# Performance work log

Hardware: AMD Instinct MI355X
Metric: run time of the kernel (lower is better)

The kernel has to match this reference:

```python
"""One inference step of a 1-layer hybrid streaming encoder (Griffin-style parallel branches).

Each layer: RMSNorm -> one combined input projection whose columns are split among
  (a) stick-breaking attention (8 heads x 64, no softmax, no positional encoding, strictly causal per frame)
  (b) short gated convolution mixer (512 channels: y = B * conv3(C * x_in), causal depthwise width 3)
  (c) two per-channel sigmoid branch gates (D_MODEL wide each);
each branch is projected to D_MODEL, merged by its gate, then one output projection; residual add;
RMSNorm -> squared-ReLU MLP (4*D_MODEL); residual add; per-layer input embedding p[i] projected to
D_MODEL and gated by sigmoid of a projection of the RMSNormed residual; residual add. Final RMSNorm.

Inputs:
  x_prompt (BATCH, SEQ, D_MODEL), x_sample (DEC_BATCH, DEC_SEQ, D_MODEL)
  p_prompt (DEPTH, BATCH, SEQ, 256), p_sample (DEPTH, DEC_BATCH, DEC_SEQ, 256)
  cache_k, cache_v (DEPTH, DEC_BATCH, PAST_LEN, N_HEADS, HEAD_DIM)  K/V rows of the cached frames
  cache_conv (DEPTH, DEC_BATCH, CONV_K-1, CONV_WIDTH)              last conv input rows
Output tuple:
  (y_prompt (BATCH, SEQ, D_MODEL),
   y_sample (DEC_BATCH, DEC_SEQ, D_MODEL),
   k_prompt (DEPTH, BATCH, SEQ, N_HEADS, HEAD_DIM), v_prompt (same),
   conv_prompt (DEPTH, BATCH, CONV_K-1, CONV_WIDTH),
   k_sample (DEPTH, DEC_BATCH, DEC_SEQ, N_HEADS, HEAD_DIM), v_sample (same),
   conv_sample (DEPTH, DEC_BATCH, CONV_K-1, CONV_WIDTH))
"""
import math
import jax, jax.numpy as jnp
from jax import lax
import numpy as np

D_MODEL = 1024
BATCH = 4
SEQ = 8192
DEPTH = 1
DEC_BATCH = 32
DEC_SEQ = 32
PAST_LEN = 2048

N_HEADS = 8
HEAD_DIM = 64
SB_WIDTH = N_HEADS * HEAD_DIM
CONV_WIDTH = 512
CONV_K = 3
PLE_DIM = 256
D_FF = 4 * D_MODEL
Q_BLOCK = 128
EPS = 1e-6
SPLITS = tuple(int(s) for s in np.cumsum([SB_WIDTH, SB_WIDTH, SB_WIDTH, CONV_WIDTH, CONV_WIDTH, CONV_WIDTH, D_MODEL]))
N_PROJ = 3 * SB_WIDTH + 3 * CONV_WIDTH + 2 * D_MODEL


def rmsnorm(x, g):
    xf = x.astype(jnp.float32)
    y = xf * lax.rsqrt(jnp.mean(xf * xf, axis=-1, keepdims=True) + EPS)
    return y.astype(x.dtype) * g


def stick_breaking(q, k, v, q_pos, k_pos):
    """q (B,Tq,H,D), k/v (B,Tk,H,D), q_pos (Tq,), k_pos (Tk,). Strictly causal (s < t).
    A[t,s] = beta[t,s] * prod_{s<j<t} (1 - beta[t,j]), in log space."""
    scale = 1.0 / math.sqrt(HEAD_DIM)
    z = jnp.einsum('bqhd,bkhd->bhqk', q.astype(jnp.float32), k.astype(jnp.float32)) * scale
    mask = k_pos[None, :] < q_pos[:, None]
    log_1m = jnp.where(mask, jax.nn.log_sigmoid(-z), 0.0)
    tail = lax.cumsum(log_1m, axis=3, reverse=True) - log_1m
    a = jnp.where(mask, jnp.exp(jax.nn.log_sigmoid(z) + tail), 0.0)
    out = jnp.einsum('bhqk,bkhd->bqhd', a, v.astype(jnp.float32))
    return out.astype(v.dtype)


def sb_prompt(q, k, v):
    """Sweep 128-query blocks over the whole prompt; keys are all prompt frames (masked)."""
    b, t, h, d = q.shape
    nb = t // Q_BLOCK
    qb = q.reshape(b, nb, Q_BLOCK, h, d).swapaxes(0, 1)
    pos = jnp.arange(t, dtype=jnp.int32).reshape(nb, Q_BLOCK)
    kpos = jnp.arange(t, dtype=jnp.int32)
    out = lax.map(lambda a: stick_breaking(a[0], k, v, a[1], kpos), (qb, pos))
    return out.swapaxes(0, 1).reshape(b, t, h, d)


def causal_conv(u, buf, w):
    """Depthwise causal conv of width CONV_K. u (B,T,C), buf (B,CONV_K-1,C), w (CONV_K,C)."""
    t = u.shape[1]
    up = jnp.concatenate([buf, u], axis=1)
    y = sum(w[j] * up[:, j:j + t] for j in range(CONV_K))
    return y, up[:, -(CONV_K - 1):]


def layer(x, p, attend, conv_buf, g_mix, w_in, conv_w, w_attn_out, w_conv_out, w_o,
          g_ffn, w_up, w_down, g_ple, w_ple_gate, w_ple):
    b, t, _ = x.shape
    h = rmsnorm(x, g_mix)
    proj = h @ w_in
    q, k, v, cb, cc, cx, ga, gc = jnp.split(proj, SPLITS, axis=-1)
    q = q.reshape(b, t, N_HEADS, HEAD_DIM)
    k = k.reshape(b, t, N_HEADS, HEAD_DIM)
    v = v.reshape(b, t, N_HEADS, HEAD_DIM)
    y_attn = attend(q, k, v).reshape(b, t, SB_WIDTH) @ w_attn_out
    conv_out, new_buf = causal_conv(cc * cx, conv_buf, conv_w)
    y_conv = (cb * conv_out) @ w_conv_out
    merged = jax.nn.sigmoid(ga) * y_attn + jax.nn.sigmoid(gc) * y_conv
    x = x + merged @ w_o
    f = jnp.square(jax.nn.relu(rmsnorm(x, g_ffn) @ w_up)) @ w_down
    x = x + f
    x = x + jax.nn.sigmoid(rmsnorm(x, g_ple) @ w_ple_gate) * (p @ w_ple)
    return x, k, v, new_buf


def setup_inputs(seed: int = 0) -> dict:
    key = jax.random.key(seed)
    ks = jax.random.split(key, 24)
    f32 = jnp.float32
    n = lambda k, shape, s: jax.random.normal(k, shape, f32) * s
    return {
        "x_prompt": n(ks[0], (BATCH, SEQ, D_MODEL), 1.0),
        "x_sample": n(ks[1], (DEC_BATCH, DEC_SEQ, D_MODEL), 1.0),
        "p_prompt": n(ks[2], (DEPTH, BATCH, SEQ, PLE_DIM), 1.0),
        "p_sample": n(ks[3], (DEPTH, DEC_BATCH, DEC_SEQ, PLE_DIM), 1.0),
        "cache_k": n(ks[4], (DEPTH, DEC_BATCH, PAST_LEN, N_HEADS, HEAD_DIM), 1.0),
        "cache_v": n(ks[5], (DEPTH, DEC_BATCH, PAST_LEN, N_HEADS, HEAD_DIM), 1.0),
        "cache_conv": n(ks[6], (DEPTH, DEC_BATCH, CONV_K - 1, CONV_WIDTH), 1.0),
        "g_mix": 1.0 + n(ks[7], (DEPTH, D_MODEL), 0.02),
        "w_in": n(ks[8], (DEPTH, D_MODEL, N_PROJ), D_MODEL ** -0.5),
        "conv_w": n(ks[9], (DEPTH, CONV_K, CONV_WIDTH), CONV_K ** -0.5),
        "w_attn_out": n(ks[10], (DEPTH, SB_WIDTH, D_MODEL), SB_WIDTH ** -0.5),
        "w_conv_out": n(ks[11], (DEPTH, CONV_WIDTH, D_MODEL), CONV_WIDTH ** -0.5),
        "w_o": n(ks[12], (DEPTH, D_MODEL, D_MODEL), D_MODEL ** -0.5),
        "g_ffn": 1.0 + n(ks[13], (DEPTH, D_MODEL), 0.02),
        "w_up": n(ks[14], (DEPTH, D_MODEL, D_FF), D_MODEL ** -0.5),
        "w_down": n(ks[15], (DEPTH, D_FF, D_MODEL), D_FF ** -0.5),
        "g_ple": 1.0 + n(ks[16], (DEPTH, D_MODEL), 0.02),
        "w_ple_gate": n(ks[17], (DEPTH, D_MODEL, D_MODEL), D_MODEL ** -0.5),
        "w_ple": n(ks[18], (DEPTH, PLE_DIM, D_MODEL), PLE_DIM ** -0.5),
        "g_final": 1.0 + n(ks[19], (D_MODEL,), 0.02),
    }


def reference(x_prompt, x_sample, p_prompt, p_sample, cache_k, cache_v, cache_conv,
              g_mix, w_in, conv_w, w_attn_out, w_conv_out, w_o,
              g_ffn, w_up, w_down, g_ple, w_ple_gate, w_ple, g_final):
    xp, xs = x_prompt, x_sample
    kp_l, vp_l, cp_l, ks_l, vs_l, cs_l = [], [], [], [], [], []
    for i in range(DEPTH):
        w = (g_mix[i], w_in[i], conv_w[i], w_attn_out[i], w_conv_out[i], w_o[i],
             g_ffn[i], w_up[i], w_down[i], g_ple[i], w_ple_gate[i], w_ple[i])
        buf0 = jnp.zeros((xp.shape[0], CONV_K - 1, CONV_WIDTH), xp.dtype)
        xp, kp, vp, cp = layer(xp, p_prompt[i], sb_prompt, buf0, *w)
        ck, cv = cache_k[i], cache_v[i]
        past = ck.shape[1]

        def sb_sample(q, k, v, ck=ck, cv=cv, past=past):
            t = q.shape[1]
            kk = jnp.concatenate([ck, k], axis=1)
            vv = jnp.concatenate([cv, v], axis=1)
            q_pos = past + jnp.arange(t, dtype=jnp.int32)
            k_pos = jnp.arange(past + t, dtype=jnp.int32)
            return stick_breaking(q, kk, vv, q_pos, k_pos)

        xs, ks_, vs_, cs = layer(xs, p_sample[i], sb_sample, cache_conv[i], *w)
        kp_l.append(kp); vp_l.append(vp); cp_l.append(cp)
        ks_l.append(ks_); vs_l.append(vs_); cs_l.append(cs)
    y_prompt = rmsnorm(xp, g_final)
    y_sample = rmsnorm(xs, g_final)
    return (y_prompt, y_sample,
            jnp.stack(kp_l), jnp.stack(vp_l), jnp.stack(cp_l),
            jnp.stack(ks_l), jnp.stack(vs_l), jnp.stack(cs_l))
```

## Files before the change

kernel.hip:

```cpp
#include <hip/hip_runtime.h>
#include <hip/hip_cooperative_groups.h>
#include <cstdio>
#include <cstdint>
namespace cg = cooperative_groups;

#define DI __device__ __forceinline__
typedef unsigned short bf16_t;
typedef short bf16x8 __attribute__((ext_vector_type(8)));
typedef float f32x4 __attribute__((ext_vector_type(4)));
typedef float f32x2 __attribute__((ext_vector_type(2)));
typedef float f32x16 __attribute__((ext_vector_type(16)));
typedef unsigned u32x4 __attribute__((ext_vector_type(4)));
typedef unsigned u32x2 __attribute__((ext_vector_type(2)));
typedef __bf16 bf16v2 __attribute__((ext_vector_type(2)));

constexpr int D = 1024, NPROJ = 5120, MP = 32768, MS = 1024, M = MP + MS, SEQ = 8192, DSEQ = 32, PAST = 2048;
constexpr int NH = 8, HD = 64, SBW = 512, CW = 512, PLE = 256, DFF = 4096, P4W = 4096;
constexpr float EPS = 1e-6f;
constexpr size_t O_Y = 0, O_KP = (size_t)M * D, O_VP = O_KP + (size_t)MP * SBW, O_CP = O_VP + (size_t)MP * SBW,
                 O_KS = O_CP + 4 * 2 * CW, O_VS = O_KS + (size_t)MS * SBW, O_CS = O_VS + (size_t)MS * SBW;
constexpr size_t W_IN = 0, W_AO = W_IN + (size_t)NPROJ * D * 2, W_CO = W_AO + (size_t)D * SBW * 2, W_O = W_CO + (size_t)D * CW * 2,
                 W_UP = W_O + (size_t)D * D * 2, W_DN = W_UP + (size_t)DFF * D * 2, W_PG = W_DN + (size_t)D * DFF * 2,
                 W_PL = W_PG + (size_t)D * D * 2, W_RS0 = W_PL + (size_t)D * PLE * 2, W_SS = W_RS0 + (size_t)M * 4,
                 W_PB = W_SS + (size_t)3 * M * 4, W_RA = W_PB + (size_t)M * PLE * 2, W_RB = W_RA + (size_t)M * D * 2,
// ... 1 lines not shown

struct Params {
  const float *x_p, *x_s, *p_p, *p_s, *cache_k, *cache_v, *cache_conv;
  const float *g_mix, *w_in, *conv_w, *w_ao, *w_co, *w_o, *g_ffn, *w_up, *w_dn, *g_ple, *w_pg, *w_pl, *g_final;
  float* out; unsigned char* ws;
};

extern __shared__ __attribute__((aligned(16))) unsigned char dyn_lds[];

DI unsigned pk2(float lo, float hi) { f32x2 f = {lo, hi}; bf16v2 b = __builtin_convertvector(f, bf16v2); return __builtin_bit_cast(unsigned, b); }
DI float bf2f(unsigned h16) { return __uint_as_float(h16 << 16); }
DI float bflo(unsigned u) { return __uint_as_float(u << 16); }
DI float bfhi(unsigned u) { return __uint_as_float(u & 0xffff0000u); }
DI bf16x8 cvt8(f32x4 a, f32x4 b) { u32x4 u = {pk2(a.x, a.y), pk2(a.z, a.w), pk2(b.x, b.y), pk2(b.z, b.w)}; return __builtin_bit_cast(bf16x8, u); }
DI float sigmoidf_(float v) { return 1.f / (1.f + __expf(-v)); }
DI float wave_sum(float v) {
#pragma unroll
  for (int o = 1; o < 64; o <<= 1) v += __shfl_xor(v, o);
  return v;
}

constexpr int BM = 256, BK = 64, HALF = 128, NXCD = 8, WGM = 8, HT = HALF * BK, SHM_B = 8 * HT * 2;
DI int lds_byte(int r, int c) { int st = (r >> 4) * 2 + (c >> 5), rr = r & 15, cc = c & 31, ob = rr * 64 + cc * 2; return st * 1024 + (ob ^ (((ob >> 9) & 1) << 5)); }
DI void stage_rc(int b, int& R, int& C) { int st = b / 1024, sb = b % 1024, swz = sb ^ (((sb >> 9) & 1) << 5); R = (st >> 1) * 16 + swz / 64; C = (st & 1) * 32 + (swz % 64) / 2; }

DI bool tile_order(int i, int G, int c, int nM, int nN, int& pm, int& pn) {
  const int nwg = nM * nN; const long L = (long)i * G + c; if (L >= nwg) return false;
  int wgid = (int)L; { const int q = nwg / NXCD, r = nwg % NXCD, xcd = wgid % NXCD, off = wgid / NXCD; wgid = (xcd < r ? xcd * (q + 1) : r * (q + 1) + (xcd - r) * q) + off; }
  const int nig = WGM * nN, gid = wgid / nig, fm = gid * WGM, gsz = (nM - fm) < WGM ? (nM - fm) : WGM;
  pm = fm + ((wgid % nig) % gsz); pn = (wgid % nig) / gsz; return true;
}

typedef f32x4 acc_t[2][2][4][2];
DI void gemm_kloop(const bf16_t* __restrict__ A, const bf16_t* __restrict__ Bt, const int K, const int brow, const int bcol, acc_t& acc, const int ld) {
  bf16_t* shm = (bf16_t*)dyn_lds;
  int tid = threadIdx.x; asm volatile("" : "+v"(tid));
#define SA(b, h) (shm + ((b) * 2 + (h)) * HT)
#define SB(b, h) (shm + (4 + (b) * 2 + (h)) * HT)
#define STAGE(P, BASE, br, kt) do { const char* _ub = (const char*)(BASE) + ((size_t)(br) * ld + (size_t)(kt) * BK) * 2; \
    __builtin_amdgcn_global_load_lds((const unsigned*)(_ub + voff0), (unsigned*)((char*)(P) + wbase), 16, 0, 0); \
    __builtin_amdgcn_global_load_lds((const unsigned*)(_ub + voff1), (unsigned*)((char*)(P) + wbase + 8192), 16, 0, 0); } while (0)
#define LDA(dst, b, h) for (int m = 0; m < 4; ++m) for (int k = 0; k < 2; ++k) \
    dst[m][k] = *reinterpret_cast<const bf16x8*>((char*)SA(b, h) + lds_byte(wr * 64 + m * 16 + fr, k * 32 + fq * 8))
#define LDB(dst, b, h) for (int n = 0; n < 2; ++n) for (int k = 0; k < 2; ++k) \
    dst[n][k] = *reinterpret_cast<const bf16x8*>((char*)SB(b, h) + lds_byte(wc * 32 + n * 16 + fr, k * 32 + fq * 8))
#define MMA(ai, bj, At_, Bt_) do { __builtin_amdgcn_s_setprio(1); \
    for (int m = 0; m < 4; ++m) for (int n = 0; n < 2; ++n) for (int k = 0; k < 2; ++k) \
      acc[ai][bj][m][n] = __builtin_amdgcn_mfma_f32_16x16x32_bf16(Bt_[n][k], At_[m][k], acc[ai][bj][m][n], 0, 0, 0); \
    __builtin_amdgcn_s_setprio(0); } while (0)
#define WAIT_V(n) asm volatile("s_waitcnt vmcnt(" #n ")" ::: "memory")
#define WAIT_L(n) asm volatile("s_waitcnt lgkmcnt(" #n ")" ::: "memory")
#define BAR __builtin_amdgcn_s_barrier()
#define SCHED __builtin_amdgcn_sched_barrier(0)
  const int wid = tid >> 6, lane = tid & 63, wr = wid >> 2, wc = wid & 3, fr = lane & 15, fq = lane >> 4;
  bf16x8 At[4][2], B0[2][2], B1[2][2];
  const int nt = K / BK;
  const int wbase = __builtin_amdgcn_readfirstlane((tid & ~63) * 16);
  unsigned voff0, voff1;
  { int r_, c_; stage_rc(tid * 16, r_, c_); voff0 = (unsigned)(r_ * ld + c_) * 2u; stage_rc(tid * 16 + 8192, r_, c_); voff1 = (unsigned)(r_ * ld + c_) * 2u; }
  STAGE(SB(0, 0), Bt, bcol, 0); STAGE(SA(0, 0), A, brow, 0);
  STAGE(SB(0, 1), Bt, bcol + HALF, 0); STAGE(SA(0, 1), A, brow + HALF, 0);
  if (wr == 1) BAR;
  WAIT_V(4); BAR;
  STAGE(SB(1, 0), Bt, bcol, 1); STAGE(SA(1, 0), A, brow, 1); STAGE(SB(1, 1), Bt, bcol + HALF, 1);
  WAIT_V(6); BAR;
  for (int t = 0; t < nt - 2; t += 2) {
    LDB(B0, 0, 0); SCHED; LDA(At, 0, 0); STAGE(SA(1, 1), A, brow + HALF, t + 1);
    WAIT_L(8); BAR; WAIT_L(0); MMA(0, 0, At, B0); BAR; SCHED;
    LDB(B1, 0, 1); STAGE(SB(0, 0), Bt, bcol, t + 2);
    BAR; WAIT_L(0); MMA(0, 1, At, B1); BAR;
    LDA(At, 0, 1); STAGE(SA(0, 0), A, brow, t + 2);
    BAR; WAIT_L(0); MMA(1, 0, At, B0); BAR; SCHED;
    STAGE(SB(0, 1), Bt, bcol + HALF, t + 2);
    WAIT_V(6); BAR; MMA(1, 1, At, B1); BAR;
    LDB(B0, 1, 0); SCHED; LDA(At, 1, 0); STAGE(SA(0, 1), A, brow + HALF, t + 2);
    WAIT_L(8); BAR; WAIT_L(0); MMA(0, 0, At, B0); BAR; SCHED;
    LDB(B1, 1, 1); STAGE(SB(1, 0), Bt, bcol, t + 3);
    BAR; WAIT_L(0); MMA(0, 1, At, B1); BAR;
    LDA(At, 1, 1); STAGE(SA(1, 0), A, brow, t + 3);
    BAR; WAIT_L(0); MMA(1, 0, At, B0); BAR; SCHED;
    STAGE(SB(1, 1), Bt, bcol + HALF, t + 3);
    WAIT_V(6); BAR; MMA(1, 1, At, B1); BAR;
  }
  { LDB(B0, 0, 0); LDA(At, 0, 0); STAGE(SA(1, 1), A, brow + HALF, nt - 1);
    BAR; WAIT_L(0); MMA(0, 0, At, B0); BAR;
    LDB(B1, 0, 1); BAR; WAIT_L(0); MMA(0, 1, At, B1); BAR;
    LDA(At, 0, 1); WAIT_V(4); BAR; WAIT_L(0); MMA(1, 0, At, B0); MMA(1, 1, At, B1); BAR; }
  { LDB(B0, 1, 0); LDA(At, 1, 0); WAIT_V(2); BAR; WAIT_L(0); MMA(0, 0, At, B0); BAR;
    LDB(B1, 1, 1); WAIT_V(0); BAR; WAIT_L(0); MMA(0, 1, At, B1); BAR;
    LDA(At, 1, 1); BAR; WAIT_L(0); MMA(1, 0, At, B0); MMA(1, 1, At, B1); BAR; }
  if (wr == 0) BAR;
}
template <class F>
DI void epi_call(acc_t& acc, const int brow, const int bcol, const F& f) {
  int tid2 = threadIdx.x, brow2 = brow, bcol2 = bcol;
  asm volatile("" : "+v"(tid2), "+s"(brow2), "+s"(bcol2));
  const int wid2 = tid2 >> 6, lane2 = tid2 & 63;
  f(acc, brow2, bcol2, wid2 >> 2, wid2 & 3, lane2 & 15, lane2 >> 4);
}
template <class Epi>
DI void gemm_tile(const bf16_t* __restrict__ A, const bf16_t* __restrict__ Bt, const int K, const int brow, const int bcol, const Epi& epi) {
  acc_t acc = {};
  gemm_kloop(A, Bt, K, brow, bcol, acc, K);
  epi_call(acc, brow, bcol, epi);
}

template <class Epi>
DI void gemm_phase(const bf16_t* A, const bf16_t* Bt, int Mrows, int N, int K, const Epi& epi) {
  const int nM = Mrows / BM, nN = N / BM;
  for (int i = 0;; ++i) {
    int pm, pn; if (!tile_order(i, gridDim.x, blockIdx.x, nM, nN, pm, pn)) break;
    gemm_tile(A, Bt, K, pm * BM, pn * BM, epi);
  }
}

DI void st_bf16x4(bf16_t* p, f32x4 v) { u32x2 u = {pk2(v.x, v.y), pk2(v.z, v.w)}; *(u32x2*)p = u; }
DI f32x4 ld_bf16x4(const bf16_t* p) { u32x2 u = *(const u32x2*)p; f32x4 v = {bflo(u.x), bfhi(u.x), bflo(u.y), bfhi(u.y)}; return v; }

#define EPI_ROWS for (int ai = 0; ai < 2; ++ai) for (int m = 0; m < 4; ++m)
#define EPI_COLS for (int bj = 0; bj < 2; ++bj) for (int n = 0; n < 2; ++n)
#define EPI_BJ for (int bj = 0; bj < 2; ++bj)
#define EPI_ROW (brow + ai * HALF + wr * 64 + m * 16 + fr)
#define EPI_COL (bcol + bj * HALF + wc * 32 + n * 16 + fq * 4)
#define EPI_COL8 (bcol + bj * HALF + wc * 32 + fq * 8)
DI void st_bf16x8(bf16_t* p, f32x4 a, f32x4 b) { u32x4 u = {pk2(a.x, a.y), pk2(a.z, a.w), pk2(b.x, b.y), pk2(b.z, b.w)}; *(u32x4*)p = u; }
DI void unpack8(const u32x4 u, f32x4& a, f32x4& b) { a = (f32x4){bflo(u.x), bfhi(u.x), bflo(u.y), bfhi(u.y)}; b = (f32x4){bflo(u.z), bfhi(u.z), bflo(u.w), bfhi(u.w)}; }

struct EpiIn {
  const float* rs0; bf16_t* proj4; float* out;
  DI void operator()(const acc_t& acc, int brow, int bcol, int wr, int wc, int fr, int fq) const {
    float rr[2][4];
#pragma unroll
    EPI_ROWS rr[ai][m] = rs0[EPI_ROW];
    if (bcol >= 512 && bcol < 1536) {
#pragma unroll
      EPI_ROWS { const int row = EPI_ROW; const float r = rr[ai][m];
#pragma unroll
        EPI_COLS { const int col = EPI_COL; f32x4 v = acc[ai][bj][m][n] * r;
          const int isv = bcol >= 1024; const int c = col - (isv ? 1024 : 512);
          float* dst = (row < MP) ? out + (isv ? O_VP : O_KP) + (size_t)row * SBW + c : out + (isv ? O_VS : O_KS) + (size_t)(row - MP) * SBW + c;
          *(f32x4*)dst = v; } }
    } else if (bcol < 2048) {
      const float sc = (bcol < 512) ? 0.18033688011112042f   : 1.f; const int sh = (bcol < 512) ? 0 : 1024;
#pragma unroll
      EPI_ROWS { const int row = EPI_ROW; const float r = rr[ai][m] * sc;
#pragma unroll
// ... 177 lines not shown
      vf[q] = __builtin_bit_cast(bf16x8, v); } } while (0)
  attn_load(k0p, v0p, i, half, kr, vr);
  ATTN_CVT();
  for (int it = 0; it < nblk; ++it) {
    { const int itn = (it + 1 < nblk) ? it + 1 : it;
      attn_load(k1p - (size_t)itn * 32 * SBW, v1p - (size_t)itn * 32 * SBW, i, half, kr, vr); }
    __builtin_amdgcn_sched_barrier(0);
    f32x16 sacc = {};
#pragma unroll
    for (int s = 0; s < 4; ++s) sacc = MFMA32(kf[s], qf[s], sacc);
    float a[16];
    if (it == 0) attn_weights<true>(sacc, i, half, C, a); else attn_weights<false>(sacc, i, half, C, a);
#pragma unroll
    for (int s = 0; s < 2; ++s) {
      u32x4 pu = {pk2(a[8 * s], a[8 * s + 1]), pk2(a[8 * s + 2], a[8 * s + 3]), pk2(a[8 * s + 4], a[8 * s + 5]), pk2(a[8 * s + 6], a[8 * s + 7])};
      const bf16x8 pf = __builtin_bit_cast(bf16x8, pu);
      o0 = MFMA32(vf[2 * s], pf, o0);
      o1 = MFMA32(vf[2 * s + 1], pf, o1); }
    if (__all(C == 0.f)) break;
    __builtin_amdgcn_sched_barrier(0);
    ATTN_CVT();
  }
  bf16_t* op = attn + (size_t)(qtok0 + i) * SBW + h * HD + 4 * half;
#pragma unroll
  for (int g = 0; g < 4; ++g) {
    f32x4 a0 = {o0[4 * g], o0[4 * g + 1], o0[4 * g + 2], o0[4 * g + 3]}; st_bf16x4(op + 8 * g, a0);
    f32x4 a1 = {o1[4 * g], o1[4 * g + 1], o1[4 * g + 2], o1[4 * g + 3]}; st_bf16x4(op + 32 + 8 * g, a1); }
}

DI void conv_items(const Params& p) {
  const bf16_t* proj4 = (const bf16_t*)(p.ws + W_RC);
  bf16_t* convg = (bf16_t*)(p.ws + W_RB) + (size_t)M * SBW;
  const int total = (M / 8) * (CW / 8);
  for (int idx = blockIdx.x * blockDim.x + threadIdx.x; idx < total; idx += gridDim.x * blockDim.x) {
    const int tok0 = (idx >> 6) * 8, c0 = (idx & 63) * 8;
    int b, t0, T; const float* buf; float* nb;
    if (tok0 < MP) { b = tok0 >> 13; t0 = tok0 & (SEQ - 1); T = SEQ; buf = nullptr; nb = p.out + O_CP + (size_t)b * 2 * CW; }
    else { const int s = tok0 - MP; b = s >> 5; t0 = s & (DSEQ - 1); T = DSEQ; buf = p.cache_conv + (size_t)b * 2 * CW; nb = p.out + O_CS + (size_t)b * 2 * CW; }
    const bf16_t* row = proj4 + (size_t)tok0 * P4W + c0;
    u32x4 ur[10], cr[8];
#pragma unroll
    for (int j = 0; j < 8; ++j) { ur[j + 2] = *(const u32x4*)(row + (size_t)j * P4W + 1024); cr[j] = *(const u32x4*)(row + (size_t)j * P4W + 512); }
    float w0[8], w1[8], w2[8];
#pragma unroll
    for (int e = 0; e < 8; ++e) { w0[e] = p.conv_w[c0 + e]; w1[e] = p.conv_w[CW + c0 + e]; w2[e] = p.conv_w[2 * CW + c0 + e]; }
    float um2[8], um1[8];
    if (t0 > 0) { const u32x4 x2 = *(const u32x4*)(row - 2 * (size_t)P4W + 1024), x1 = *(const u32x4*)(row - (size_t)P4W + 1024);
#pragma unroll
      for (int e = 0; e < 4; ++e) { um2[2 * e] = bflo(x2[e]); um2[2 * e + 1] = bfhi(x2[e]); um1[2 * e] = bflo(x1[e]); um1[2 * e + 1] = bfhi(x1[e]); } }
    else {
#pragma unroll
      for (int e = 0; e < 8; ++e) { um2[e] = buf ? buf[c0 + e] : 0.f; um1[e] = buf ? buf[CW + c0 + e] : 0.f; } }
#pragma unroll
    for (int j = 0; j < 8; ++j) {
      float u0[8], cbv[8], o[8];
#pragma unroll
      for (int e = 0; e < 4; ++e) { u0[2 * e] = bflo(ur[j + 2][e]); u0[2 * e + 1] = bfhi(ur[j + 2][e]); cbv[2 * e] = bflo(cr[j][e]); cbv[2 * e + 1] = bfhi(cr[j][e]); }
#pragma unroll
      for (int e = 0; e < 8; ++e) o[e] = cbv[e] * (w0[e] * um2[e] + w1[e] * um1[e] + w2[e] * u0[e]);
      u32x4 ov = {pk2(o[0], o[1]), pk2(o[2], o[3]), pk2(o[4], o[5]), pk2(o[6], o[7])};
      *(u32x4*)(convg + (size_t)(tok0 + j) * CW + c0) = ov;
      if (t0 + j >= T - 2) { float* d = nb + (size_t)(t0 + j - (T - 2)) * CW + c0;
#pragma unroll
        for (int e = 0; e < 8; ++e) d[e] = u0[e]; }
#pragma unroll
      for (int e = 0; e < 8; ++e) { um2[e] = um1[e]; um1[e] = u0[e]; }
    }
// ... 32 lines not shown
    if ((++sp & 255u) == 0u) { if (xb_ld(&bar[XB_TMO])) break; if (sp > XB_SPIN_CAP) { atomicAdd(&bar[XB_TMO], 1u); break; } }
  }
  nloc = mine > 0u ? mine : 1u; nx = cnt > 0u ? cnt : 1u;
}
DI void xcd_barrier(const XcdBarrier& b) {
  asm volatile("s_waitcnt vmcnt(0)" ::: "memory");
  __syncthreads();
  if (threadIdx.x == 0) {
    unsigned* bar = b.bar;
    __builtin_amdgcn_s_waitcnt(0);
    unsigned nloc = b.st[0], nx = b.st[1];
    if (nloc == 0u) { xcd_barrier_complete(bar, b.x, nloc, nx); b.st[0] = nloc; b.st[1] = nx; }
    const unsigned old = xb_add(&bar[XB_XSUB(b.x)], 1u);
    const unsigned gen = old / nloc;
    if (old + 1u == (gen + 1u) * nloc) {
      __builtin_amdgcn_fence(__ATOMIC_RELEASE, "agent");
      asm volatile("s_waitcnt vmcnt(0)" ::: "memory");
      const unsigned og = xb_add(&bar[XB_TOP], 1u);
      const unsigned tg = og / nx;
      if (og + 1u == (tg + 1u) * nx) xb_add(&bar[XB_TOPGEN], 1u);
      else XB_SPIN(xb_ld(&bar[XB_TOPGEN]) == tg, bar);
      __builtin_amdgcn_fence(__ATOMIC_ACQUIRE, "agent");
      xb_add(&bar[XB_XGEN(b.x)], 1u);
      asm volatile("s_waitcnt vmcnt(0)" ::: "memory");
    } else {
      XB_SPIN(xb_ld(&bar[XB_XGEN(b.x)]) == gen, bar);
      __builtin_amdgcn_fence(__ATOMIC_ACQUIRE, "agent");
      asm volatile("s_waitcnt vmcnt(0)" ::: "memory");
    }
  }
  __syncthreads();
}

__global__ void __launch_bounds__(512, 2) fwd_megakernel(Params p) {
  cg::grid_group grid = cg::this_grid();
  const int NGW = gridDim.x * 8, NT = gridDim.x * blockDim.x;
#define PHASE_IDS int tid_ = threadIdx.x; asm volatile("" : "+v"(tid_)); const int lane = tid_ & 63, wave = tid_ >> 6, gw = blockIdx.x * 8 + wave, gtid = blockIdx.x * 512 + tid_; (void)lane; (void)wave; (void)gw; (void)gtid;
  unsigned char* ws = p.ws;
  bf16_t *wInT = (bf16_t*)(ws + W_IN), *wAoT = (bf16_t*)(ws + W_AO), *wCoT = (bf16_t*)(ws + W_CO), *wOT = (bf16_t*)(ws + W_O),
         *wUpT = (bf16_t*)(ws + W_UP), *wDnT = (bf16_t*)(ws + W_DN), *wPgT = (bf16_t*)(ws + W_PG), *wPlT = (bf16_t*)(ws + W_PL);
  float* rs0 = (float*)(ws + W_RS0); float* ss = (float*)(ws + W_SS);
  bf16_t* PE = (bf16_t*)(ws + W_PE);
  bf16_t *pb = (bf16_t*)(ws + W_PB), *RA = (bf16_t*)(ws + W_RA), *RB = (bf16_t*)(ws + W_RB), *RC = (bf16_t*)(ws + W_RC);
  float* y = p.out + O_Y;
  constexpr int I0 = (D / 64) * (NPROJ / 32), I1 = (SBW / 64) * (D / 32), I2 = I1, I3 = (D / 64) * (D / 32), I4 = (D / 64) * (DFF / 32),
                  I5 = (DFF / 64) * (D / 32), I6 = I3, I7 = (PLE / 64) * (D / 32), NI = I0 + I1 + I2 + I3 + I4 + I5 + I6 + I7;
  __shared__ uint4 xb_words;
  if (threadIdx.x == 0) xb_words = make_uint4(0u, 0u, 0u, 0u);
  __syncthreads();
  const XcdBarrier xb = xcd_barrier_post((unsigned*)(ws + W_BAR), (volatile LAS unsigned*)&xb_words);

  {
    PHASE_IDS
    float* scr = (float*)dyn_lds + wave * (64 * 33);
    for (int it = gw; it < I0 + I1 + I2 + I7; it += NGW) {
      int r = it;
      if (r < I0) { transpose_item<true>(p.w_in, p.g_mix, D, NPROJ, wInT, scr, r, lane); continue; } r -= I0;
      if (r < I1) { transpose_item<false>(p.w_ao, nullptr, SBW, D, wAoT, scr, r, lane); continue; } r -= I1;
      if (r < I2) { transpose_item<false>(p.w_co, nullptr, CW, D, wCoT, scr, r, lane); continue; } r -= I2;
      transpose_item<false>(p.w_pl, nullptr, PLE, D, wPlT, scr, r, lane);
    }
    for (int row0 = gw * 4; row0 < M; row0 += NGW * 4) {
      f32x4 v[4][4];
#pragma unroll
      for (int q = 0; q < 4; ++q) { const int row = row0 + q;
        const float* xr = (row < MP) ? p.x_p + (size_t)row * D : p.x_s + (size_t)(row - MP) * D;
        const f32x4* x4 = (const f32x4*)xr + lane;
#pragma unroll
        for (int j = 0; j < 4; ++j) v[q][j] = x4[64 * j]; }
#pragma unroll
      for (int q = 0; q < 4; ++q) { const int row = row0 + q; float sq = 0.f;
#pragma unroll
        for (int j = 0; j < 4; ++j) sq += (v[q][j].x * v[q][j].x + v[q][j].y * v[q][j].y) + (v[q][j].z * v[q][j].z + v[q][j].w * v[q][j].w);
        sq = wave_sum(sq);
        if (lane == 0) rs0[row] = rsqrtf(sq * (1.f / D) + EPS);
        u32x2* o8 = (u32x2*)(RA + (size_t)row * D) + lane;
#pragma unroll
        for (int j = 0; j < 4; ++j) { u32x2 o = {pk2(v[q][j].x, v[q][j].y), pk2(v[q][j].z, v[q][j].w)}; o8[64 * j] = o; } }
    }
    for (int idx0 = gtid; idx0 < M * PLE / 4; idx0 += NT * 4) {
      f32x4 v[4];
#pragma unroll
      for (int q = 0; q < 4; ++q) { const int idx = idx0 + q * NT; if (idx < M * PLE / 4) { const size_t e = (size_t)idx * 4;
          v[q] = *(const f32x4*)((e < (size_t)MP * PLE) ? p.p_p + e : p.p_s + (e - (size_t)MP * PLE)); } }
#pragma unroll
      for (int q = 0; q < 4; ++q) { const int idx = idx0 + q * NT; if (idx < M * PLE / 4) st_bf16x4(pb + (size_t)idx * 4, v[q]); }
    }
    for (int idx = gtid; idx < 3 * M; idx += NT) ss[idx] = 0.f;
  }
  if (p.ws == nullptr) grid.sync();
  xcd_barrier(xb);
  { EpiIn e{rs0, RC, p.out}; gemm_phase(RA, wInT, M, NPROJ, D, e); }
  { const int G = gridDim.x, ntl = (M / BM) * (NPROJ / BM), rem = ntl % G, c = blockIdx.x;
    const int nidle = (rem == 0) ? G : G - rem, q = (rem == 0) ? c : c - rem;
    if (q >= 0) { EpiPe e{PE};
      for (int t = q; t < (M / BM) * (D / BM); t += nidle) gemm_tile(pb, wPlT, PLE, (t >> 2) * BM, (t & 3) * BM, e); } }
  xcd_barrier(xb);
  { PHASE_IDS
    constexpr int NU = (MP / 32 / 8) * NH;
    const int upb = (NU + gridDim.x - 1) / gridDim.x;
    for (int j = 0; j < upb; ++j) { const int u = blockIdx.x * upb + j; if (u >= NU) break;
      const int bh = u >> 5, g = u & 31; attn_task(p, (bh >> 3) * (SEQ / 32) + g * 8 + wave, bh & 7, lane); }
    for (int sb = 0; sb < MS / DSEQ; ++sb) if ((sb * 8 + (sb & 7)) % gridDim.x == blockIdx.x) attn_task(p, MP / 32 + sb, wave, lane); }
  conv_items(p);
  xcd_barrier(xb);
  {
    const int nM = M / BM, nN = D / BM;
    for (int i = 0;; ++i) { int pm, pn; if (!tile_order(i, gridDim.x, blockIdx.x, nM, nN, pm, pn)) break;
      acc_t acc = {};
      gemm_kloop(RB, wAoT, SBW, pm * BM, pn * BM, acc, SBW);
      { EpiGate<false> e{RC, 2048, nullptr}; epi_call(acc, pm * BM, pn * BM, e); }
      gemm_kloop(RB + (size_t)M * SBW, wCoT, CW, pm * BM, pn * BM, acc, CW);
      { EpiGate<true> e{RC, 3072, RA}; epi_call(acc, pm * BM, pn * BM, e); } }
    { const int G = gridDim.x, rem = (nM * nN) % G, c = blockIdx.x; const int nidle = (rem == 0) ? G : G - rem, q = (rem == 0) ? c : c - rem;
      if (q >= 0) { PHASE_IDS
        float* scr = (float*)dyn_lds + wave * (64 * 33);
        for (int it = q * 8 + wave; it < I3 + I4; it += nidle * 8) {
          if (it < I3) transpose_item<false>(p.w_o, nullptr, D, D, wOT, scr, it, lane);
          else transpose_item<false>(p.w_up, p.g_ffn, D, DFF, wUpT, scr, it - I3, lane); } } }
  }
  xcd_barrier(xb);
  { EpiRes<0> e{p.x_p, p.x_s, nullptr, RB, ss, nullptr, nullptr}; gemm_phase(RA, wOT, M, D, D, e); }
  xcd_barrier(xb);
  { EpiUp e{ss, RC}; gemm_phase(RB, wUpT, M, DFF, D, e); }
  { const int G = gridDim.x, rem = ((M / BM) * (DFF / BM)) % G, c = blockIdx.x; const int nidle = (rem == 0) ? G : G - rem, q = (rem == 0) ? c : c - rem;
    if (q >= 0) { PHASE_IDS
      float* scr = (float*)dyn_lds + wave * (64 * 33);
      for (int it = q * 8 + wave; it < I5 + I6; it += nidle * 8) {
        if (it < I5) transpose_item<false>(p.w_dn, nullptr, DFF, D, wDnT, scr, it, lane);
        else transpose_item<false>(p.w_pg, p.g_ple, D, D, wPgT, scr, it - I5, lane); } } }
  xcd_barrier(xb);
  { EpiRes<1> e{nullptr, nullptr, RB, RA, ss + M, nullptr, nullptr}; gemm_phase(RC, wDnT, MP, D, DFF, e); }
  { float* part = (float*)(ws + W_PB);
    for (int j = blockIdx.x; j < (MS / BM) * (D / BM) * 4; j += gridDim.x) { const int pm = j >> 4, pn = (j >> 2) & 3, kq = j & 3;
      acc_t acc = {};
      gemm_kloop(RC + (size_t)MP * DFF + kq * (DFF / 4), wDnT + kq * (DFF / 4), DFF / 4, pm * BM, pn * BM, acc, DFF);
      EpiPartial e{part + (size_t)kq * MS * D}; epi_call(acc, pm * BM, pn * BM, e); } }
  xcd_barrier(xb);
  { PHASE_IDS
    const float* part = (const float*)(ws + W_PB);
    for (int r = gw; r < MS; r += NGW) { const int row = MP + r; float sq = 0.f;
#pragma unroll
      for (int j = 0; j < 4; ++j) { const int col = j * 256 + lane * 4;
        f32x4 v = ld_bf16x4(RB + (size_t)row * D + col);
#pragma unroll
        for (int kq = 0; kq < 4; ++kq) v += *(const f32x4*)(part + ((size_t)kq * MS + r) * D + col);
        st_bf16x4(RA + (size_t)row * D + col, v); sq += (v.x * v.x + v.y * v.y) + (v.z * v.z + v.w * v.w); }
      sq = wave_sum(sq);
      if (lane == 0) ss[M + row] = sq; } }
  xcd_barrier(xb);
  { EpiRes<2> e{nullptr, nullptr, RA, RC, ss + 2 * M, ss + M, PE}; gemm_phase(RA, wPgT, M, D, D, e); }
  xcd_barrier(xb);
  { PHASE_IDS
  for (int idx0 = gtid; idx0 < M * (D / 8); idx0 += NT * 4) {
    u32x4 xv[4]; float rv[4];
#pragma unroll
    for (int q = 0; q < 4; ++q) { const int idx = idx0 + q * NT; if (idx < M * (D / 8)) { const int row = idx >> 7, c = (idx & 127) * 8;
        xv[q] = *(const u32x4*)(RC + (size_t)row * D + c); rv[q] = ss[2 * M + row]; } }
#pragma unroll
    for (int q = 0; q < 4; ++q) { const int idx = idx0 + q * NT; if (idx < M * (D / 8)) { const int row = idx >> 7, c = (idx & 127) * 8;
        const float r = rsqrtf(rv[q] * (1.f / D) + EPS); f32x4 a0, a1; unpack8(xv[q], a0, a1);
        const f32x4 g0 = *(const f32x4*)(p.g_final + c), g1 = *(const f32x4*)(p.g_final + c + 4);
        *(f32x4*)(y + (size_t)row * D + c) = a0 * r * g0; *(f32x4*)(y + (size_t)row * D + c + 4) = a1 * r * g1; } }
  } }
}

extern "C" void kernel_launch(void* const* d_in, const int* in_sizes, int n_in, void* d_out, int out_size, void* d_ws, size_t ws_size, hipStream_t stream) {
  static int grid_blocks = 0;
  if (grid_blocks == 0) {
    if (ws_size < W_END) { fprintf(stderr, "kernel_launch: workspace too small (%zu < %zu)\n", ws_size, (size_t)W_END); grid_blocks = -1; return; }
    int dev = 0, cus = 0, per_cu = 0;
    hipGetDevice(&dev);
    hipDeviceGetAttribute(&cus, hipDeviceAttributeMultiprocessorCount, dev);
    hipFuncSetAttribute((const void*)fwd_megakernel, hipFuncAttributeMaxDynamicSharedMemorySize, SHM_B);
    hipOccupancyMaxActiveBlocksPerMultiprocessor(&per_cu, (const void*)fwd_megakernel, 512, SHM_B);
    if (per_cu < 1) { fprintf(stderr, "kernel_launch: occupancy query says %d blocks/CU\n", per_cu); per_cu = 1; }
    grid_blocks = cus;
  }
  if (grid_blocks < 0) return;
  Params p{};
  p.x_p = (const float*)d_in[0]; p.x_s = (const float*)d_in[1]; p.p_p = (const float*)d_in[2]; p.p_s = (const float*)d_in[3];
  p.cache_k = (const float*)d_in[4]; p.cache_v = (const float*)d_in[5]; p.cache_conv = (const float*)d_in[6];
  p.g_mix = (const float*)d_in[7]; p.w_in = (const float*)d_in[8]; p.conv_w = (const float*)d_in[9]; p.w_ao = (const float*)d_in[10];
  p.w_co = (const float*)d_in[11]; p.w_o = (const float*)d_in[12]; p.g_ffn = (const float*)d_in[13]; p.w_up = (const float*)d_in[14];
  p.w_dn = (const float*)d_in[15]; p.g_ple = (const float*)d_in[16]; p.w_pg = (const float*)d_in[17]; p.w_pl = (const float*)d_in[18];
  p.g_final = (const float*)d_in[19];
  p.out = (float*)d_out; p.ws = (unsigned char*)d_ws;
  (void)hipMemsetAsync((unsigned char*)d_ws + W_BAR, 0, XCD_BAR_WORDS * 4, stream);
  void* args[] = {&p};
  hipError_t e = hipLaunchCooperativeKernel((const void*)fwd_megakernel, dim3(grid_blocks), dim3(512), args, SHM_B, stream);
  if (e != hipSuccess) fprintf(stderr, "cooperative launch failed: %s (grid %d)\n", hipGetErrorString(e), grid_blocks);
}
```

Baseline: 1.520 ms.

## Stream GEMM tiles through a persistent pipeline with cross-tile prefetch and split-K tails

Replaces the per-tile GEMM k-loop with a persistent streaming loop that takes work items from a scheduler object and prefetches the next tile's first K-slices during the current tile's tail, which removes the pipeline drain and refill between tiles. Per-phase schedulers fold the decode-row split-K tiles into the same stream for the down and PLE-gate projections. The final sample-row gate, residual and RMSNorm are fused into the last elementwise pass, and a conv pass skips some blocks when the grid has 256 blocks. This adds scheduling complexity and risks LDS or hazard bugs around tile boundaries.

```diff
diff --git a/kernel.hip b/kernel.hip
--- a/kernel.hip
+++ b/kernel.hip
@@ -57,18 +57,32 @@
 }
 
 typedef f32x4 acc_t[2][2][4][2];
-DI void gemm_kloop(const bf16_t* __restrict__ A, const bf16_t* __restrict__ Bt, const int K, const int brow, const int bcol, acc_t& acc, const int ld) {
-  bf16_t* shm = (bf16_t*)dyn_lds;
+struct Item { const char* cA; const char* cB; int brow, bcol, nt, tag; };
+template <class F>
+DI void epi_call(acc_t& acc, const int brow, const int bcol, const F& f) {
+  int tid2 = threadIdx.x, brow2 = brow, bcol2 = bcol;
+  asm volatile("" : "+v"(tid2), "+s"(brow2), "+s"(bcol2));
+  const int wid2 = tid2 >> 6, lane2 = tid2 & 63;
+  f(acc, brow2, bcol2, wid2 >> 2, wid2 & 3, lane2 & 15, lane2 >> 4);
+}
+template <class Sched>
+DI void gemm_stream(const int ld, const Sched& sch) {
+  char* lds = (char*)dyn_lds;
   int tid = threadIdx.x; asm volatile("" : "+v"(tid));
-#define SA(b, h) (shm + ((b) * 2 + (h)) * HT)
-#define SB(b, h) (shm + (4 + (b) * 2 + (h)) * HT)
-#define STAGE(P, BASE, br, kt) do { const char* _ub = (const char*)(BASE) + ((size_t)(br) * ld + (size_t)(kt) * BK) * 2; \
-    __builtin_amdgcn_global_load_lds((const unsigned*)(_ub + voff0), (unsigned*)((char*)(P) + wbase), 16, 0, 0); \
-    __builtin_amdgcn_global_load_lds((const unsigned*)(_ub + voff1), (unsigned*)((char*)(P) + wbase + 8192), 16, 0, 0); } while (0)
+  const int wid = tid >> 6, lane = tid & 63, wr = wid >> 2, wc = wid & 3, fr = lane & 15, fq = lane >> 4;
+  const int wbase = __builtin_amdgcn_readfirstlane((tid & ~63) * 16);
+  unsigned voff0, voff1;
+  { int r_, c_; stage_rc(tid * 16, r_, c_); voff0 = (unsigned)(r_ * ld + c_) * 2u; stage_rc(tid * 16 + 8192, r_, c_); voff1 = (unsigned)(r_ * ld + c_) * 2u; }
+  const size_t kstep = (size_t)BK * 2, hstep = (size_t)HALF * ld * 2;
+#define SA(b, h) (((b) * 2 + (h)) * (HT * 2))
+#define SB(b, h) ((4 + (b) * 2 + (h)) * (HT * 2))
+#define STAGE(bufoff, gbase) do { const char* _ub = (gbase); \
+    __builtin_amdgcn_global_load_lds((const unsigned*)(_ub + voff0), (unsigned*)(lds + (bufoff) + wbase), 16, 0, 0); \
+    __builtin_amdgcn_global_load_lds((const unsigned*)(_ub + voff1), (unsigned*)(lds + (bufoff) + wbase + 8192), 16, 0, 0); } while (0)
 #define LDA(dst, b, h) for (int m = 0; m < 4; ++m) for (int k = 0; k < 2; ++k) \
-    dst[m][k] = *reinterpret_cast<const bf16x8*>((char*)SA(b, h) + lds_byte(wr * 64 + m * 16 + fr, k * 32 + fq * 8))
+    dst[m][k] = *reinterpret_cast<const bf16x8*>(lds + SA(b, h) + lds_byte(wr * 64 + m * 16 + fr, k * 32 + fq * 8))
 #define LDB(dst, b, h) for (int n = 0; n < 2; ++n) for (int k = 0; k < 2; ++k) \
-    dst[n][k] = *reinterpret_cast<const bf16x8*>((char*)SB(b, h) + lds_byte(wc * 32 + n * 16 + fr, k * 32 + fq * 8))
+    dst[n][k] = *reinterpret_cast<const bf16x8*>(lds + SB(b, h) + lds_byte(wc * 32 + n * 16 + fr, k * 32 + fq * 8))
 #define MMA(ai, bj, At_, Bt_) do { __builtin_amdgcn_s_setprio(1); \
     for (int m = 0; m < 4; ++m) for (int n = 0; n < 2; ++n) for (int k = 0; k < 2; ++k) \
       acc[ai][bj][m][n] = __builtin_amdgcn_mfma_f32_16x16x32_bf16(Bt_[n][k], At_[m][k], acc[ai][bj][m][n], 0, 0, 0); \
@@ -77,66 +91,70 @@
 #define WAIT_L(n) asm volatile("s_waitcnt lgkmcnt(" #n ")" ::: "memory")
 #define BAR __builtin_amdgcn_s_barrier()
 #define SCHED __builtin_amdgcn_sched_barrier(0)
-  const int wid = tid >> 6, lane = tid & 63, wr = wid >> 2, wc = wid & 3, fr = lane & 15, fq = lane >> 4;
+  Item cur, nxt; int ui = 0;
+  if (!sch.next(0, cur)) return;
+  acc_t acc = {};
   bf16x8 At[4][2], B0[2][2], B1[2][2];
-  const int nt = K / BK;
-  const int wbase = __builtin_amdgcn_readfirstlane((tid & ~63) * 16);
-  unsigned voff0, voff1;
-  { int r_, c_; stage_rc(tid * 16, r_, c_); voff0 = (unsigned)(r_ * ld + c_) * 2u; stage_rc(tid * 16 + 8192, r_, c_); voff1 = (unsigned)(r_ * ld + c_) * 2u; }
-  STAGE(SB(0, 0), Bt, bcol, 0); STAGE(SA(0, 0), A, brow, 0);
-  STAGE(SB(0, 1), Bt, bcol + HALF, 0); STAGE(SA(0, 1), A, brow + HALF, 0);
+  const char* cA = cur.cA; const char* cB = cur.cB;
+  STAGE(SB(0, 0), cB); STAGE(SA(0, 0), cA); STAGE(SB(0, 1), cB + hstep); STAGE(SA(0, 1), cA + hstep);
   if (wr == 1) BAR;
   WAIT_V(4); BAR;
-  STAGE(SB(1, 0), Bt, bcol, 1); STAGE(SA(1, 0), A, brow, 1); STAGE(SB(1, 1), Bt, bcol + HALF, 1);
+  STAGE(SB(1, 0), cB + kstep); STAGE(SA(1, 0), cA + kstep); STAGE(SB(1, 1), cB + hstep + kstep);
   WAIT_V(6); BAR;
-  for (int t = 0; t < nt - 2; t += 2) {
-    LDB(B0, 0, 0); SCHED; LDA(At, 0, 0); STAGE(SA(1, 1), A, brow + HALF, t + 1);
-    WAIT_L(8); BAR; WAIT_L(0); MMA(0, 0, At, B0); BAR; SCHED;
-    LDB(B1, 0, 1); STAGE(SB(0, 0), Bt, bcol, t + 2);
-    BAR; WAIT_L(0); MMA(0, 1, At, B1); BAR;
-    LDA(At, 0, 1); STAGE(SA(0, 0), A, brow, t + 2);
-    BAR; WAIT_L(0); MMA(1, 0, At, B0); BAR; SCHED;
-    STAGE(SB(0, 1), Bt, bcol + HALF, t + 2);
-    WAIT_V(6); BAR; MMA(1, 1, At, B1); BAR;
-    LDB(B0, 1, 0); SCHED; LDA(At, 1, 0); STAGE(SA(0, 1), A, brow + HALF, t + 2);
-    WAIT_L(8); BAR; WAIT_L(0); MMA(0, 0, At, B0); BAR; SCHED;
-    LDB(B1, 1, 1); STAGE(SB(1, 0), Bt, bcol, t + 3);
-    BAR; WAIT_L(0); MMA(0, 1, At, B1); BAR;
-    LDA(At, 1, 1); STAGE(SA(1, 0), A, brow, t + 3);
-    BAR; WAIT_L(0); MMA(1, 0, At, B0); BAR; SCHED;
-    STAGE(SB(1, 1), Bt, bcol + HALF, t + 3);
-    WAIT_V(6); BAR; MMA(1, 1, At, B1); BAR;
-  }
-  { LDB(B0, 0, 0); LDA(At, 0, 0); STAGE(SA(1, 1), A, brow + HALF, nt - 1);
-    BAR; WAIT_L(0); MMA(0, 0, At, B0); BAR;
-    LDB(B1, 0, 1); BAR; WAIT_L(0); MMA(0, 1, At, B1); BAR;
-    LDA(At, 0, 1); WAIT_V(4); BAR; WAIT_L(0); MMA(1, 0, At, B0); MMA(1, 1, At, B1); BAR; }
-  { LDB(B0, 1, 0); LDA(At, 1, 0); WAIT_V(2); BAR; WAIT_L(0); MMA(0, 0, At, B0); BAR;
-    LDB(B1, 1, 1); WAIT_V(0); BAR; WAIT_L(0); MMA(0, 1, At, B1); BAR;
-    LDA(At, 1, 1); BAR; WAIT_L(0); MMA(1, 0, At, B0); MMA(1, 1, At, B1); BAR; }
+  for (;;) {
+    const bool has_next = sch.next(ui + 1, nxt);
+    const char* nA = has_next ? nxt.cA : cA; const char* nB = has_next ? nxt.cB : cB;
+    const int nt = cur.nt;
+    for (int t = 0; t < nt; t += 2) {
+      const bool last = (t == nt - 2);
+      const char* a1 = cA + (size_t)(t + 1) * kstep;
+      const char* a2 = last ? nA : cA + (size_t)(t + 2) * kstep; const char* b2 = last ? nB : cB + (size_t)(t + 2) * kstep;
+      const char* a3 = a2 + kstep; const char* b3 = b2 + kstep;
+      LDB(B0, 0, 0); SCHED; LDA(At, 0, 0); STAGE(SA(1, 1), a1 + hstep);
+      WAIT_L(8); BAR; WAIT_L(0); MMA(0, 0, At, B0); BAR; SCHED;
+      LDB(B1, 0, 1); STAGE(SB(0, 0), b2);
+      BAR; WAIT_L(0); MMA(0, 1, At, B1); BAR;
+      LDA(At, 0, 1); STAGE(SA(0, 0), a2);
+      BAR; WAIT_L(0); MMA(1, 0, At, B0); BAR; SCHED;
+      STAGE(SB(0, 1), b2 + hstep);
+      WAIT_V(6); BAR; MMA(1, 1, At, B1); BAR;
+      LDB(B0, 1, 0); SCHED; LDA(At, 1, 0); STAGE(SA(0, 1), a2 + hstep);
+      WAIT_L(8); BAR; WAIT_L(0); MMA(0, 0, At, B0); BAR; SCHED;
+      LDB(B1, 1, 1); STAGE(SB(1, 0), b3);
+      BAR; WAIT_L(0); MMA(0, 1, At, B1); BAR;
+      LDA(At, 1, 1); STAGE(SA(1, 0), a3);
+      BAR; WAIT_L(0); MMA(1, 0, At, B0); BAR; SCHED;
+      STAGE(SB(1, 1), b3 + hstep);
+      WAIT_V(6); BAR; MMA(1, 1, At, B1); BAR;
+    }
+    const bool keep = sch.epi(acc, cur);
+    if (!has_next) break;
+    if (!keep) {
+#pragma unroll
+      for (int a_ = 0; a_ < 2; ++a_)
+#pragma unroll
+        for (int b_ = 0; b_ < 2; ++b_)
+#pragma unroll
+          for (int m = 0; m < 4; ++m)
+#pragma unroll
+            for (int n = 0; n < 2; ++n) acc[a_][b_][m][n] = (f32x4){0.f, 0.f, 0.f, 0.f}; }
+    cur = nxt; cA = nA; cB = nB; ++ui;
+  }
+  WAIT_V(0);
   if (wr == 0) BAR;
-}
-template <class F>
-DI void epi_call(acc_t& acc, const int brow, const int bcol, const F& f) {
-  int tid2 = threadIdx.x, brow2 = brow, bcol2 = bcol;
-  asm volatile("" : "+v"(tid2), "+s"(brow2), "+s"(bcol2));
-  const int wid2 = tid2 >> 6, lane2 = tid2 & 63;
-  f(acc, brow2, bcol2, wid2 >> 2, wid2 & 3, lane2 & 15, lane2 >> 4);
+  BAR;
 }
 template <class Epi>
-DI void gemm_tile(const bf16_t* __restrict__ A, const bf16_t* __restrict__ Bt, const int K, const int brow, const int bcol, const Epi& epi) {
-  acc_t acc = {};
-  gemm_kloop(A, Bt, K, brow, bcol, acc, K);
-  epi_call(acc, brow, bcol, epi);
-}
-
+struct SchedStd {
+  const bf16_t* A; const bf16_t* Bt; int nM, nN, K; Epi e;
+  DI bool next(int i, Item& it) const { int pm, pn; if (!tile_order(i, gridDim.x, blockIdx.x, nM, nN, pm, pn)) return false;
+    it.brow = pm * BM; it.bcol = pn * BM; it.cA = (const char*)(A + (size_t)it.brow * K); it.cB = (const char*)(Bt + (size_t)it.bcol * K); it.nt = K / BK; it.tag = 0; return true; }
+  DI bool epi(acc_t& acc, const Item& it) const { epi_call(acc, it.brow, it.bcol, e); return false; }
+};
 template <class Epi>
 DI void gemm_phase(const bf16_t* A, const bf16_t* Bt, int Mrows, int N, int K, const Epi& epi) {
-  const int nM = Mrows / BM, nN = N / BM;
-  for (int i = 0;; ++i) {
-    int pm, pn; if (!tile_order(i, gridDim.x, blockIdx.x, nM, nN, pm, pn)) break;
-    gemm_tile(A, Bt, K, pm * BM, pn * BM, epi);
-  }
+  const SchedStd<Epi> sch{A, Bt, Mrows / BM, N / BM, K, epi};
+  gemm_stream(K, sch);
 }
 
 DI void st_bf16x4(bf16_t* p, f32x4 v) { u32x2 u = {pk2(v.x, v.y), pk2(v.z, v.w)}; *(u32x2*)p = u; }
@@ -380,7 +398,11 @@
   const bf16_t* proj4 = (const bf16_t*)(p.ws + W_RC);
   bf16_t* convg = (bf16_t*)(p.ws + W_RB) + (size_t)M * SBW;
   const int total = (M / 8) * (CW / 8);
-  for (int idx = blockIdx.x * blockDim.x + threadIdx.x; idx < total; idx += gridDim.x * blockDim.x) {
+  int rank = blockIdx.x, nact = gridDim.x;
+  if (gridDim.x == 256) {
+    const int c = blockIdx.x; if ((c & 7) == ((c >> 3) & 7)) return;
+    rank = c - (8 * (c >> 6) + ((c & 63) + 8) / 9); nact = 256 - 32; }
+  for (int idx = rank * blockDim.x + threadIdx.x; idx < total; idx += nact * blockDim.x) {
     const int tok0 = (idx >> 6) * 8, c0 = (idx & 63) * 8;
     int b, t0, T; const float* buf; float* nb;
     if (tok0 < MP) { b = tok0 >> 13; t0 = tok0 & (SEQ - 1); T = SEQ; buf = nullptr; nb = p.out + O_CP + (size_t)b * 2 * CW; }
@@ -479,6 +501,49 @@
   __syncthreads();
 }
 
+struct SchedPe {
+  const bf16_t* pb; const bf16_t* wPlT; int q, nidle; EpiPe e;
+  DI bool next(int i, Item& it) const { const int t = q + i * nidle; if (q < 0 || t >= (M / BM) * (D / BM)) return false;
+    it.brow = (t >> 2) * BM; it.bcol = (t & 3) * BM; it.cA = (const char*)(pb + (size_t)it.brow * PLE); it.cB = (const char*)(wPlT + (size_t)it.bcol * PLE); it.nt = PLE / BK; it.tag = 0; return true; }
+  DI bool epi(acc_t& acc, const Item& it) const { epi_call(acc, it.brow, it.bcol, e); return false; }
+};
+struct SchedP3 {
+  const bf16_t *attn, *convg, *wAoT, *wCoT; const bf16_t* proj4; bf16_t* merged;
+  DI bool next(int i, Item& it) const { int pm, pn; if (!tile_order(i >> 1, gridDim.x, blockIdx.x, M / BM, D / BM, pm, pn)) return false;
+    it.brow = pm * BM; it.bcol = pn * BM; it.tag = i & 1; it.nt = SBW / BK;
+    it.cA = (const char*)(((i & 1) ? convg : attn) + (size_t)it.brow * SBW); it.cB = (const char*)(((i & 1) ? wCoT : wAoT) + (size_t)it.bcol * SBW); return true; }
+  DI bool epi(acc_t& acc, const Item& it) const {
+    if (it.tag == 0) { const EpiGate<false> e{proj4, 2048, nullptr}; epi_call(acc, it.brow, it.bcol, e); return true; }
+    const EpiGate<true> e{proj4, 3072, merged}; epi_call(acc, it.brow, it.bcol, e); return false; }
+};
+struct SchedP6 {
+  const bf16_t *u, *wDnT; float* part; EpiRes<1> e;
+  DI bool next(int i, Item& it) const { const int G = gridDim.x, c = blockIdx.x; int pm, pn;
+    if (tile_order(i, G, c, MP / BM, D / BM, pm, pn)) { it.brow = pm * BM; it.bcol = pn * BM; it.nt = DFF / BK; it.tag = 0;
+      it.cA = (const char*)(u + (size_t)it.brow * DFF); it.cB = (const char*)(wDnT + (size_t)it.bcol * DFF); return true; }
+    const int ntl = (MP / BM) * (D / BM), nmine = (c < ntl) ? (ntl - c + G - 1) / G : 0, j = c + (i - nmine) * G;
+    if (j >= (MS / BM) * (D / BM) * 4) return false;
+    const int kq = j & 3; it.brow = (j >> 4) * BM; it.bcol = ((j >> 2) & 3) * BM; it.nt = DFF / 4 / BK; it.tag = 1 + kq;
+    it.cA = (const char*)(u + (size_t)(MP + it.brow) * DFF + kq * (DFF / 4)); it.cB = (const char*)(wDnT + (size_t)it.bcol * DFF + kq * (DFF / 4)); return true; }
+  DI bool epi(acc_t& acc, const Item& it) const {
+    if (it.tag == 0) { epi_call(acc, it.brow, it.bcol, e); return false; }
+    const EpiPartial ep{part + (size_t)(it.tag - 1) * MS * D}; epi_call(acc, it.brow, it.bcol, ep); return false; }
+};
+
+struct SchedP7 {
+  const bf16_t *x2b, *wPgT; float* part; EpiRes<2> e;
+  DI bool next(int i, Item& it) const { const int G = gridDim.x, c = blockIdx.x; int pm, pn;
+    if (tile_order(i, G, c, MP / BM, D / BM, pm, pn)) { it.brow = pm * BM; it.bcol = pn * BM; it.nt = D / BK; it.tag = 0;
+      it.cA = (const char*)(x2b + (size_t)it.brow * D); it.cB = (const char*)(wPgT + (size_t)it.bcol * D); return true; }
+    const int ntl = (MP / BM) * (D / BM), nmine = (c < ntl) ? (ntl - c + G - 1) / G : 0, j = c + (i - nmine) * G;
+    if (j >= (MS / BM) * (D / BM) * 4) return false;
+    const int kq = j & 3; it.brow = (j >> 4) * BM; it.bcol = ((j >> 2) & 3) * BM; it.nt = D / 4 / BK; it.tag = 1 + kq;
+    it.cA = (const char*)(x2b + (size_t)(MP + it.brow) * D + kq * (D / 4)); it.cB = (const char*)(wPgT + (size_t)it.bcol * D + kq * (D / 4)); return true; }
+  DI bool epi(acc_t& acc, const Item& it) const {
+    if (it.tag == 0) { epi_call(acc, it.brow, it.bcol, e); return false; }
+    const EpiPartial ep{part + (size_t)(it.tag - 1) * MS * D}; epi_call(acc, it.brow, it.bcol, ep); return false; }
+};
+
 __global__ void __launch_bounds__(512, 2) fwd_megakernel(Params p) {
   cg::grid_group grid = cg::this_grid();
   const int NGW = gridDim.x * 8, NT = gridDim.x * blockDim.x;
@@ -540,8 +605,7 @@
   { EpiIn e{rs0, RC, p.out}; gemm_phase(RA, wInT, M, NPROJ, D, e); }
   { const int G = gridDim.x, ntl = (M / BM) * (NPROJ / BM), rem = ntl % G, c = blockIdx.x;
     const int nidle = (rem == 0) ? G : G - rem, q = (rem == 0) ? c : c - rem;
-    if (q >= 0) { EpiPe e{PE};
-      for (int t = q; t < (M / BM) * (D / BM); t += nidle) gemm_tile(pb, wPlT, PLE, (t >> 2) * BM, (t & 3) * BM, e); } }
+    const SchedPe sp{pb, wPlT, q, nidle, EpiPe{PE}}; gemm_stream(PLE, sp); }
   xcd_barrier(xb);
   { PHASE_IDS
     constexpr int NU = (MP / 32 / 8) * NH;
@@ -553,12 +617,7 @@
   xcd_barrier(xb);
   {
     const int nM = M / BM, nN = D / BM;
-    for (int i = 0;; ++i) { int pm, pn; if (!tile_order(i, gridDim.x, blockIdx.x, nM, nN, pm, pn)) break;
-      acc_t acc = {};
-      gemm_kloop(RB, wAoT, SBW, pm * BM, pn * BM, acc, SBW);
-      { EpiGate<false> e{RC, 2048, nullptr}; epi_call(acc, pm * BM, pn * BM, e); }
-      gemm_kloop(RB + (size_t)M * SBW, wCoT, CW, pm * BM, pn * BM, acc, CW);
-      { EpiGate<true> e{RC, 3072, RA}; epi_call(acc, pm * BM, pn * BM, e); } }
+    { const SchedP3 s3{RB, RB + (size_t)M * SBW, wAoT, wCoT, RC, RA}; gemm_stream(SBW, s3); }
     { const int G = gridDim.x, rem = (nM * nN) % G, c = blockIdx.x; const int nidle = (rem == 0) ? G : G - rem, q = (rem == 0) ? c : c - rem;
       if (q >= 0) { PHASE_IDS
         float* scr = (float*)dyn_lds + wave * (64 * 33);
@@ -577,12 +636,7 @@
         if (it < I5) transpose_item<false>(p.w_dn, nullptr, DFF, D, wDnT, scr, it, lane);
         else transpose_item<false>(p.w_pg, p.g_ple, D, D, wPgT, scr, it - I5, lane); } } }
   xcd_barrier(xb);
-  { EpiRes<1> e{nullptr, nullptr, RB, RA, ss + M, nullptr, nullptr}; gemm_phase(RC, wDnT, MP, D, DFF, e); }
-  { float* part = (float*)(ws + W_PB);
-    for (int j = blockIdx.x; j < (MS / BM) * (D / BM) * 4; j += gridDim.x) { const int pm = j >> 4, pn = (j >> 2) & 3, kq = j & 3;
-      acc_t acc = {};
-      gemm_kloop(RC + (size_t)MP * DFF + kq * (DFF / 4), wDnT + kq * (DFF / 4), DFF / 4, pm * BM, pn * BM, acc, DFF);
-      EpiPartial e{part + (size_t)kq * MS * D}; epi_call(acc, pm * BM, pn * BM, e); } }
+  { const SchedP6 s6{RC, wDnT, (float*)(ws + W_PB), EpiRes<1>{nullptr, nullptr, RB, RA, ss + M, nullptr, nullptr}}; gemm_stream(DFF, s6); }
   xcd_barrier(xb);
   { PHASE_IDS
     const float* part = (const float*)(ws + W_PB);
@@ -596,20 +650,37 @@
       sq = wave_sum(sq);
       if (lane == 0) ss[M + row] = sq; } }
   xcd_barrier(xb);
-  { EpiRes<2> e{nullptr, nullptr, RA, RC, ss + 2 * M, ss + M, PE}; gemm_phase(RA, wPgT, M, D, D, e); }
+  { const SchedP7 s7{RA, wPgT, (float*)(ws + W_PB), EpiRes<2>{nullptr, nullptr, RA, RC, ss + 2 * M, ss + M, PE}}; gemm_stream(D, s7); }
   xcd_barrier(xb);
   { PHASE_IDS
-  for (int idx0 = gtid; idx0 < M * (D / 8); idx0 += NT * 4) {
+  for (int idx0 = gtid; idx0 < MP * (D / 8); idx0 += NT * 4) {
     u32x4 xv[4]; float rv[4];
 #pragma unroll
-    for (int q = 0; q < 4; ++q) { const int idx = idx0 + q * NT; if (idx < M * (D / 8)) { const int row = idx >> 7, c = (idx & 127) * 8;
+    for (int q = 0; q < 4; ++q) { const int idx = idx0 + q * NT; if (idx < MP * (D / 8)) { const int row = idx >> 7, c = (idx & 127) * 8;
         xv[q] = *(const u32x4*)(RC + (size_t)row * D + c); rv[q] = ss[2 * M + row]; } }
 #pragma unroll
-    for (int q = 0; q < 4; ++q) { const int idx = idx0 + q * NT; if (idx < M * (D / 8)) { const int row = idx >> 7, c = (idx & 127) * 8;
+    for (int q = 0; q < 4; ++q) { const int idx = idx0 + q * NT; if (idx < MP * (D / 8)) { const int row = idx >> 7, c = (idx & 127) * 8;
         const float r = rsqrtf(rv[q] * (1.f / D) + EPS); f32x4 a0, a1; unpack8(xv[q], a0, a1);
         const f32x4 g0 = *(const f32x4*)(p.g_final + c), g1 = *(const f32x4*)(p.g_final + c + 4);
         *(f32x4*)(y + (size_t)row * D + c) = a0 * r * g0; *(f32x4*)(y + (size_t)row * D + c + 4) = a1 * r * g1; } }
-  } }
+  }
+  { const float* part = (const float*)(ws + W_PB);
+    for (int r = NGW - 1 - gw; r < MS; r += NGW) { const int row = MP + r; const float r2 = rsqrtf(ss[M + row] * (1.f / D) + EPS);
+      f32x4 x3[4]; float sq = 0.f;
+#pragma unroll
+      for (int j = 0; j < 4; ++j) { const int col = j * 256 + lane * 4;
+        f32x4 gsum = *(const f32x4*)(part + (size_t)r * D + col);
+#pragma unroll
+        for (int kq = 1; kq < 4; ++kq) gsum += *(const f32x4*)(part + ((size_t)kq * MS + r) * D + col);
+        const f32x4 x2 = ld_bf16x4(RA + (size_t)row * D + col), pe4 = ld_bf16x4(PE + (size_t)row * D + col);
+        gsum = gsum * r2;
+        const f32x4 sg = {sigmoidf_(gsum.x), sigmoidf_(gsum.y), sigmoidf_(gsum.z), sigmoidf_(gsum.w)};
+        x3[j] = x2 + sg * pe4; sq += (x3[j].x * x3[j].x + x3[j].y * x3[j].y) + (x3[j].z * x3[j].z + x3[j].w * x3[j].w); }
+      sq = wave_sum(sq); const float r3 = rsqrtf(sq * (1.f / D) + EPS);
+#pragma unroll
+      for (int j = 0; j < 4; ++j) { const int col = j * 256 + lane * 4; const f32x4 g = *(const f32x4*)(p.g_final + col);
+        *(f32x4*)(y + (size_t)row * D + col) = x3[j] * r3 * g; } } }
+  }
 }
 
 extern "C" void kernel_launch(void* const* d_in, const int* in_sizes, int n_in, void* d_out, int out_size, void* d_ws, size_t ws_size, hipStream_t stream) {
```

After: 1.479 ms. -2.7%, faster.
